# Kernel tuning notes

Hardware: AMD Instinct MI355X
Metric: run time of the kernel (lower is better)

The kernel has to match this reference:

```python
import math
import jax
import jax.numpy as jnp
from jax import lax

D_MODEL = 1024
BATCH = 2
SEQ = 8192
DEPTH = 4

GRID_W = 64
CTX_LEN = 256
D_MIX = D_MODEL
W_GROUP = D_MIX // 4
EPS = 1e-6
CONV_W = 3
ROPE_BASE = 10000.0

ML_HEADS = 4
ML_DH = W_GROUP // ML_HEADS
ML_CHUNK = 64

MLA_HEADS = 4
MLA_NOPE = 64
MLA_ROPE = 32
MLA_V = W_GROUP // MLA_HEADS
MLA_Q_LORA = 256
MLA_KV_LORA = 128
ATTN_BLOCK = 128

SSD_HEADDIM = 64
SSD_HEADS = W_GROUP // SSD_HEADDIM
SSD_GROUPS = 2
SSD_STATE = 128
SSD_CHUNK = 64

S5_GROUP = 16
S5_NGROUPS = W_GROUP // S5_GROUP
S5_STATE = 64

D_FF = 2816

ML_COLS = 4 * W_GROUP + 4 * ML_HEADS
MLA_COLS = MLA_Q_LORA + MLA_KV_LORA + MLA_ROPE
SSD_COLS = 2 * W_GROUP + 2 * SSD_GROUPS * SSD_STATE + 2 * SSD_HEADS
S5_COLS = W_GROUP
P_IN = ML_COLS + MLA_COLS + SSD_COLS + S5_COLS
SPLIT_IN = (ML_COLS, ML_COLS + MLA_COLS, ML_COLS + MLA_COLS + SSD_COLS)


def rmsnorm(x, g):
    x32 = x.astype(jnp.float32)
    y = x32 * lax.rsqrt(jnp.mean(x32 * x32, axis=-1, keepdims=True) + EPS)
    return (y * g.astype(jnp.float32)).astype(x.dtype)


def modulate(h, shift, scale):
    return h * (1 + scale) + shift


def dwconv(x, w, b=None):
    pad = (CONV_W - 1) // 2
    y = lax.conv_general_dilated(x, w[:, None, :].astype(x.dtype), window_strides=(1,),
                                 padding=((pad, pad),), dimension_numbers=('NWC', 'WIO', 'NWC'),
                                 feature_group_count=x.shape[-1])
    return y if b is None else y + b


def axial_rope_tables(n_tokens, dim):
    rows = n_tokens // GRID_W
    row = jnp.broadcast_to(jnp.arange(rows)[:, None], (rows, GRID_W)).reshape(-1).astype(jnp.float32)
    col = jnp.broadcast_to(jnp.arange(GRID_W)[None, :], (rows, GRID_W)).reshape(-1).astype(jnp.float32)
    n_freq = dim // 4
    inv = ROPE_BASE ** (-jnp.arange(n_freq, dtype=jnp.float32) / n_freq)
    ang = jnp.concatenate([row[:, None] * inv, col[:, None] * inv], axis=-1)
    return jnp.cos(ang), jnp.sin(ang)


def apply_rope(x, cos, sin):
    x1, x2 = jnp.split(x.astype(jnp.float32), 2, axis=-1)
    cs, sn = cos[:, None, :], sin[:, None, :]
    return jnp.concatenate([x1 * cs - x2 * sn, x1 * sn + x2 * cs], axis=-1).astype(x.dtype)


def mlstm_chunked(q, k, v, ig, lf, state):
    bsz, nh, T, dh = q.shape
    nc = T // ML_CHUNK

    def to_chunks(a):
        return jnp.moveaxis(a.reshape(a.shape[:2] + (nc, ML_CHUNK) + a.shape[3:]), 2, 0)

    mask = jnp.tril(jnp.ones((ML_CHUNK, ML_CHUNK), dtype=bool))

    def step(carry, blk):
        C, n, m = carry
        qb, kb, vb, ib, fb = blk
        b = jnp.cumsum(fb, axis=-1)
        dmat = jnp.where(mask, b[..., :, None] - b[..., None, :] + ib[..., None, :], -jnp.inf)
        inter = b + m[..., None]
        m_t = jnp.maximum(inter, jnp.max(dmat, axis=-1))
        w_inter = jnp.exp(inter - m_t)
        s = jnp.einsum('bhtd,bhsd->bhts', qb, kb) * jnp.exp(dmat - m_t[..., None])
        num = jnp.einsum('bhts,bhse->bhte', s, vb) + w_inter[..., None] * jnp.einsum('bhtd,bhde->bhte', qb, C)
        den = jnp.sum(s, axis=-1) + w_inter * jnp.einsum('bhtd,bhd->bht', qb, n)
        h = num / jnp.maximum(jnp.abs(den), jnp.exp(-m_t))[..., None]
        b_last = b[..., -1]
        w_log = b_last[..., None] - b + ib
        m_new = jnp.maximum(b_last + m, jnp.max(w_log, axis=-1))
        decay = jnp.exp(b_last + m - m_new)
        w_s = jnp.exp(w_log - m_new[..., None])
        C = decay[..., None, None] * C + jnp.einsum('bhs,bhsd,bhse->bhde', w_s, kb, vb)
        n = decay[..., None] * n + jnp.einsum('bhs,bhsd->bhd', w_s, kb)
        return (C, n, m_new), h

    state, h = lax.scan(step, state, tuple(to_chunks(a) for a in (q, k, v, ig, lf)))
    return jnp.moveaxis(h, 0, 2).reshape(bsz, nh, T, dh), state


def mlstm_mixer(pc, pl, gate_bias, norm_g):
    def prep(p):
        q, k, v, o, g = jnp.split(p, [W_GROUP, 2 * W_GROUP, 3 * W_GROUP, 4 * W_GROUP], axis=-1)
        bsz, T = p.shape[:2]

        def heads(a):
            return jnp.moveaxis(a.astype(jnp.float32).reshape(bsz, T, ML_HEADS, ML_DH), 2, 1)

        g = jnp.moveaxis(g.astype(jnp.float32).reshape(bsz, T, 4, ML_HEADS) + gate_bias, 1, 3)
        return heads(q), heads(k) * ML_DH ** -0.5, heads(v), o, g

    qc, kc, vc, oc, gc = prep(pc)
    ql, kl, vl, ol, gl = prep(pl)
    bsz = pl.shape[0]
    zero = (jnp.zeros((bsz, ML_HEADS, ML_DH, ML_DH), jnp.float32),
            jnp.zeros((bsz, ML_HEADS, ML_DH), jnp.float32),
            jnp.zeros((bsz, ML_HEADS), jnp.float32))
    flip = lambda a: jnp.flip(a, axis=2)
    hc_sum, hl_sum = 0.0, 0.0
    for d in range(2):
        ctx_args = (qc, kc, vc, gc[:, 2 * d], jax.nn.log_sigmoid(gc[:, 2 * d + 1]))
        lat_args = (ql, kl, vl, gl[:, 2 * d], jax.nn.log_sigmoid(gl[:, 2 * d + 1]))
        if d == 1:
            ctx_args = tuple(flip(a) for a in ctx_args)
            lat_args = tuple(flip(a) for a in lat_args)
        hc, st = mlstm_chunked(*ctx_args, zero)
        hl, _ = mlstm_chunked(*lat_args, st)
        if d == 1:
            hc, hl = flip(hc), flip(hl)
        hc_sum = hc_sum + hc
        hl_sum = hl_sum + hl

    def out(h, o):
        bsz_, _, T, _ = h.shape
        h = rmsnorm(jnp.moveaxis(h, 1, 2), norm_g.reshape(ML_HEADS, ML_DH)).reshape(bsz_, T, W_GROUP)
        return (h * jax.nn.sigmoid(o.astype(jnp.float32))).astype(o.dtype)

    return out(hc_sum, oc), out(hl_sum, ol)


def mla_mixer(pc, pl, q_norm, kv_norm, w_uq, w_ukv, cos, sin):
    scale = (MLA_NOPE + MLA_ROPE) ** -0.5

    def project(p, rotate):
        cq, ckv, kr = jnp.split(p, [MLA_Q_LORA, MLA_Q_LORA + MLA_KV_LORA], axis=-1)
        bsz, T = p.shape[:2]
        q = (rmsnorm(cq, q_norm) @ w_uq).reshape(bsz, T, MLA_HEADS, MLA_NOPE + MLA_ROPE)
        kv = (rmsnorm(ckv, kv_norm) @ w_ukv).reshape(bsz, T, MLA_HEADS, MLA_NOPE + MLA_V)
        q_nope, q_rope = jnp.split(q, [MLA_NOPE], axis=-1)
        k_nope, v = jnp.split(kv, [MLA_NOPE], axis=-1)
        kr = kr[:, :, None, :]
        if rotate:
            q_rope = apply_rope(q_rope, cos, sin)
            kr = apply_rope(kr, cos, sin)
        q = jnp.concatenate([q_nope, q_rope], axis=-1)
        k = jnp.concatenate([k_nope, jnp.broadcast_to(kr, k_nope.shape[:-1] + (MLA_ROPE,))], axis=-1)
        return q, k, v

    def attend(q, k, v):
        s = jnp.einsum('bqhd,bkhd->bhqk', q, k).astype(jnp.float32) * scale
        p = jax.nn.softmax(s, axis=-1).astype(v.dtype)
        return jnp.einsum('bhqk,bkhd->bqhd', p, v)

    qc, kc, vc = project(pc, False)
    ql, kl, vl = project(pl, True)
    bsz, Tc = pc.shape[:2]
    T = pl.shape[1]
    yc = attend(qc, kc, vc).reshape(bsz, Tc, W_GROUP)
    k_all = jnp.concatenate([kl, kc], axis=1)
    v_all = jnp.concatenate([vl, vc], axis=1)
    nb = T // ATTN_BLOCK
    qb = jnp.moveaxis(ql.reshape(bsz, nb, ATTN_BLOCK, MLA_HEADS, MLA_NOPE + MLA_ROPE), 1, 0)
    yl = lax.map(lambda qq: attend(qq, k_all, v_all), qb)
    yl = jnp.moveaxis(yl, 0, 1).reshape(bsz, T, W_GROUP)
    return yc, yl


def ssd_chunked(q, k, v, la, S):
    bsz, nh, T, _ = q.shape
    nc = T // SSD_CHUNK

    def to_chunks(a):
        return jnp.moveaxis(a.reshape(a.shape[:2] + (nc, SSD_CHUNK) + a.shape[3:]), 2, 0)

    mask = jnp.tril(jnp.ones((SSD_CHUNK, SSD_CHUNK), dtype=bool))

    def step(S, blk):
        qb, kb, vb, lb = blk
        cs = jnp.cumsum(lb, axis=-1)
        decay = jnp.exp(jnp.where(mask, cs[..., :, None] - cs[..., None, :], -jnp.inf))
        y = jnp.einsum('bhts,bhsp->bhtp', jnp.einsum('bhtn,bhsn->bhts', qb, kb) * decay, vb) \
            + jnp.exp(cs)[..., None] * jnp.einsum('bhtn,bhnp->bhtp', qb, S)
        w_s = jnp.exp(cs[..., -1:] - cs)
        S = jnp.exp(cs[..., -1])[..., None, None] * S + jnp.einsum('bhs,bhsn,bhsp->bhnp', w_s, kb, vb)
        return S, y

    S, y = lax.scan(step, S, tuple(to_chunks(a) for a in (q, k, v, la)))
    return jnp.moveaxis(y, 0, 2).reshape(bsz, nh, T, v.shape[-1]), S


def ssd_mixer(pc, pl, conv_w, conv_b, a_log, dt_bias, d_skip, norm_g):
    gn = SSD_GROUPS * SSD_STATE
    rep = SSD_HEADS // SSD_GROUPS

    def prep(p):
        z, xbc, dt = jnp.split(p, [W_GROUP, 2 * W_GROUP + 2 * gn], axis=-1)
        xbc = jax.nn.silu(dwconv(xbc, conv_w, conv_b)).astype(jnp.float32)
        xs, bm, cm = jnp.split(xbc, [W_GROUP, W_GROUP + gn], axis=-1)
        bsz, T = p.shape[:2]
        xs = jnp.moveaxis(xs.reshape(bsz, T, SSD_HEADS, SSD_HEADDIM), 2, 1)
        bm = jnp.repeat(jnp.moveaxis(bm.reshape(bsz, T, SSD_GROUPS, SSD_STATE), 2, 1), rep, axis=1)
        cm = jnp.repeat(jnp.moveaxis(cm.reshape(bsz, T, SSD_GROUPS, SSD_STATE), 2, 1), rep, axis=1)
        dt = jax.nn.softplus(dt.astype(jnp.float32).reshape(bsz, T, 2, SSD_HEADS) + dt_bias)
        return z, xs, bm, cm, jnp.moveaxis(dt, 1, 3)

    zc, xc, bc, cc, dtc = prep(pc)
    zl, xl, bl, cl, dtl = prep(pl)
    bsz = pl.shape[0]
    zero = jnp.zeros((bsz, SSD_HEADS, SSD_STATE, SSD_HEADDIM), jnp.float32)
    flip = lambda a: jnp.flip(a, axis=2)
    yc = d_skip[:, None, None] * xc
    yl = d_skip[:, None, None] * xl
    for d in range(2):
        A = -jnp.exp(a_log[d])[:, None]
        ctx_args = (cc, bc * dtc[:, d, ..., None], xc, dtc[:, d] * A)
        lat_args = (cl, bl * dtl[:, d, ..., None], xl, dtl[:, d] * A)
        if d == 1:
            ctx_args = tuple(flip(a) for a in ctx_args)
            lat_args = tuple(flip(a) for a in lat_args)
        hc, S = ssd_chunked(*ctx_args, zero)
        hl, _ = ssd_chunked(*lat_args, S)
        if d == 1:
            hc, hl = flip(hc), flip(hl)
        yc = yc + hc
        yl = yl + hl

    def out(y, z):
        bsz_, _, T, _ = y.shape
        y = jnp.moveaxis(y, 1, 2).reshape(bsz_, T, W_GROUP)
        return rmsnorm(y * jax.nn.silu(z.astype(jnp.float32)), norm_g).astype(z.dtype)

# ... rest of the reference not shown
```

## Files before the change

### kernel.hip

```cpp
#include <hip/hip_runtime.h>
#include <hip/hip_cooperative_groups.h>
#include <cstdio>
#include <cstdint>
namespace cg = cooperative_groups;

#ifndef PROBE_MASK
#define PROBE_MASK 63
#endif
#ifndef ZERO_FILL
#define ZERO_FILL 0
#endif
#ifndef MULTI_LAUNCH
#define MULTI_LAUNCH 0
#endif

typedef unsigned short bf16_t;
typedef short bf16x8 __attribute__((ext_vector_type(8)));
typedef float f32x4 __attribute__((ext_vector_type(4)));
typedef unsigned u32x4 __attribute__((ext_vector_type(4)));
typedef unsigned u32x2 __attribute__((ext_vector_type(2)));
#define DI __device__ __forceinline__
#define MFMA16(a, b, c) __builtin_amdgcn_mfma_f32_16x16x32_bf16((a), (b), (c), 0, 0, 0)

constexpr int NB = 2, T = 8192, TC = 256, NL = 4;
// ... 84 lines not shown
}

constexpr int TR_PER_LAYER = 3128, P0_TR = NL * TR_PER_LAYER, P0_MOD = NL * 96, P0_CPX = NLAT * 1024 / 4096, P0_CPC = 512 * 1024 / 4096;
constexpr int P0_ZERO = (int)((WS_NEED - OFF_HY + 65535) / 65536);
constexpr int P0_ITEMS = P0_TR + P0_MOD + P0_CPX + P0_CPC + (ZERO_FILL ? P0_ZERO : 0);

DI void p0_item(const Params& p, int item, char* smem) {
  const int tid = ltid();
  if (item < P0_MOD) {
    const int l = item / 96, cb = item % 96, cl = tid & 63, kq = tid >> 6;
    float* sv = (float*)smem;
    float* red = sv + 3072;
    for (int i = tid; i < 1024; i += 256) { sv[i] = silu_f(p.c[i]); sv[1024 + i] = silu_f(p.c[1024 + i]); sv[2048 + i] = silu_f(p.c_ctx[i]); }
    __syncthreads();
    const int col = cb * 64 + cl; const float* W = p.w_mod + (size_t)l * 1024 * 6144 + col;
    float a0 = 0.f, a1 = 0.f, a2 = 0.f;
#pragma unroll 16
    for (int k = kq * 256; k < kq * 256 + 256; ++k) { const float w = W[(size_t)k * 6144]; a0 += sv[k] * w; a1 += sv[1024 + k] * w; a2 += sv[2048 + k] * w; }
    red[(kq * 3 + 0) * 64 + cl] = a0; red[(kq * 3 + 1) * 64 + cl] = a1; red[(kq * 3 + 2) * 64 + cl] = a2;
    __syncthreads();
    if (tid < 192) {
      const int s = tid >> 6; const float bm = p.b_mod[l * 6144 + col];
      const float v = red[(0 * 3 + s) * 64 + cl] + red[(1 * 3 + s) * 64 + cl] + red[(2 * 3 + s) * 64 + cl] + red[(3 * 3 + s) * 64 + cl] + bm;
      ((float*)(p.ws + OFF_MOD))[(size_t)(l * 3 + s) * 6144 + col] = v;
    }
    __syncthreads();
    return;
  }
  item -= P0_MOD;
  if (item < P0_TR) {
    const int l = item / TR_PER_LAYER; int t = item % TR_PER_LAYER; float* tile = (float*)smem;
    if (t < 704) { tr_tile(p.w_in + (size_t)l * 1024 * 2744, 1024, 2744, (bf16_t*)(p.ws + OFF_WIN) + (size_t)l * 2816 * 1024, nullptr, 0, 0, t / 44, t % 44, tile); return; }
    t -= 704;
    if (t < 24) { tr_tile(p.mla_w_uq + (size_t)l * 256 * 384, 256, 384, (bf16_t*)(p.ws + OFF_WUQ) + (size_t)l * 384 * 256, p.mla_q_norm + l * 256, 0, 256, t / 6, t % 6, tile); return; }
    t -= 24;
    if (t < 16) { tr_tile(p.mla_w_ukv + (size_t)l * 128 * 512, 128, 512, (bf16_t*)(p.ws + OFF_WUKV) + (size_t)l * 512 * 128, p.mla_kv_norm + l * 128, 0, 128, t / 8, t % 8, tile); return; }
    t -= 16;
    if (t < 16) { tr_tile(p.s5_w_glu + (size_t)l * 256 * 256, 256, 256, (bf16_t*)(p.ws + OFF_WGLU) + (size_t)l * 256 * 256, nullptr, 0, 0, t / 4, t % 4, tile); return; }
    t -= 16;
    if (t < 256) { tr_tile(p.w_out + (size_t)l * 1024 * 1024, 1024, 1024, (bf16_t*)(p.ws + OFF_WOUT) + (size_t)l * 1024 * 1024, p.ssd_norm + l * 256, 512, 768, t / 16, t % 16, tile); return; }
    t -= 256;
    if (t < 1408) { tr_tile(p.ffn_w_up + (size_t)l * 1024 * 5632, 1024, 5632, (bf16_t*)(p.ws + OFF_WUP) + (size_t)l * 5632 * 1024, nullptr, 0, 0, t / 88, t % 88, tile, (t % 88) < 44 ? (t % 88) * 128 : ((t % 88) - 44) * 128 + 64); return; }
    t -= 1408;
    tr_tile(p.ffn_w_down + (size_t)l * 2816 * 1024, 2816, 1024, (bf16_t*)(p.ws + OFF_WDN) + (size_t)l * 1024 * 2816, nullptr, 0, 0, t / 16, t % 16, tile);
    return;
  }
  item -= P0_TR;
  if (item >= P0_CPX + P0_CPC) {
    item -= P0_CPX + P0_CPC;
    char* z = p.ws + OFF_HY + (size_t)item * 65536;
    const size_t lim = WS_NEED - OFF_HY - (size_t)item * 65536;
    for (int i = 0; i < 16; ++i) { const size_t o = (size_t)(i * 256 + tid) * 16; if (o < lim) *(u32x4*)(z + o) = (u32x4){0u, 0u, 0u, 0u}; }
    return;
  }
  const float* src; float* dst;
  if (item < P0_CPX) { src = p.x + (size_t)item * 4096; dst = p.xb + (size_t)item * 4096; }
  else { item -= P0_CPX; src = p.ctx + (size_t)item * 4096; dst = (float*)(p.ws + OFF_CTX) + (size_t)item * 4096; }
  for (int i = 0; i < 4; ++i) { const int o = (i * 256 + tid) * 4; *(float4*)(dst + o) = *(const float4*)(src + o); }
}


struct TrD { const float* src; bf16_t* dst; const float* gain; int K, N, glo, ghi, tk, tn, drow0; };
DI TrD tr_desc(const Params& p, int item) {
  const int l = item / TR_PER_LAYER; int t = item % TR_PER_LAYER; TrD d; d.gain = nullptr; d.glo = 0; d.ghi = 0; d.drow0 = -1;
  if (t < 704) { d.src = p.w_in + (size_t)l * 1024 * 2744; d.K = 1024; d.N = 2744; d.dst = (bf16_t*)(p.ws + OFF_WIN) + (size_t)l * 2816 * 1024; d.tk = t / 44; d.tn = t % 44; return d; }
  t -= 704;
  if (t < 24) { d.src = p.mla_w_uq + (size_t)l * 256 * 384; d.K = 256; d.N = 384; d.dst = (bf16_t*)(p.ws + OFF_WUQ) + (size_t)l * 384 * 256; d.gain = p.mla_q_norm + l * 256; d.ghi = 256; d.tk = t / 6; d.tn = t % 6; return d; }
  t -= 24;
  if (t < 16) { d.src = p.mla_w_ukv + (size_t)l * 128 * 512; d.K = 128; d.N = 512; d.dst = (bf16_t*)(p.ws + OFF_WUKV) + (size_t)l * 512 * 128; d.gain = p.mla_kv_norm + l * 128; d.ghi = 128; d.tk = t / 8; d.tn = t % 8; return d; }
  t -= 16;
  if (t < 16) { d.src = p.s5_w_glu + (size_t)l * 256 * 256; d.K = 256; d.N = 256; d.dst = (bf16_t*)(p.ws + OFF_WGLU) + (size_t)l * 256 * 256; d.tk = t / 4; d.tn = t % 4; return d; }
  t -= 16;
  if (t < 256) { d.src = p.w_out + (size_t)l * 1024 * 1024; d.K = 1024; d.N = 1024; d.dst = (bf16_t*)(p.ws + OFF_WOUT) + (size_t)l * 1024 * 1024; d.gain = p.ssd_norm + l * 256; d.glo = 512; d.ghi = 768; d.tk = t / 16; d.tn = t % 16; return d; }
  t -= 256;
  if (t < 1408) { d.src = p.ffn_w_up + (size_t)l * 1024 * 5632; d.K = 1024; d.N = 5632; d.dst = (bf16_t*)(p.ws + OFF_WUP) + (size_t)l * 5632 * 1024; d.tk = t / 88; d.tn = t % 88;
    d.drow0 = d.tn < 44 ? d.tn * 128 : (d.tn - 44) * 128 + 64; return d; }
  t -= 1408;
  d.src = p.ffn_w_down + (size_t)l * 2816 * 1024; d.K = 2816; d.N = 1024; d.dst = (bf16_t*)(p.ws + OFF_WDN) + (size_t)l * 1024 * 2816; d.tk = t / 16; d.tn = t % 16; return d;
}
DI void tr_load(const TrD& d, float4 (&v)[4]) {
  const int tid = ltid(), c4 = tid & 15, rq = tid >> 4;
  const bool vec = (d.N & 3) == 0;
#pragma unroll
  for (int rr = 0; rr < 4; ++rr) {
    const int r = rr * 16 + rq, k = d.tk * 64 + r, n = d.tn * 64 + c4 * 4;
    const float* s = d.src + (size_t)k * d.N + n;
    if (vec && n + 3 < d.N) v[rr] = *(const float4*)s;
    else { v[rr].x = n < d.N ? s[0] : 0.f; v[rr].y = n + 1 < d.N ? s[1] : 0.f; v[rr].z = n + 2 < d.N ? s[2] : 0.f; v[rr].w = n + 3 < d.N ? s[3] : 0.f; }
  }
}
DI void tr_finish(const TrD& d, const float4 (&v)[4], float* tile) {
  const int tid = ltid(), c4 = tid & 15, rq = tid >> 4;
#pragma unroll
  for (int rr = 0; rr < 4; ++rr) {
    const int r = rr * 16 + rq, k = d.tk * 64 + r;
    float4 x = v[rr];
    if (d.gain && k >= d.glo && k < d.ghi) { const float g = d.gain[k - d.glo]; x.x *= g; x.y *= g; x.z *= g; x.w *= g; }
    *(float4*)(tile + r * 68 + c4 * 4) = x;
  }
  __syncthreads();
#pragma unroll
  for (int q = 0; q < 2; ++q) {
    const int id = tid + 256 * q, n = id >> 3, k0 = (id & 7) * 8;
    u32x4 o;
    o.x = pack2(tile[(k0 + 0) * 68 + n], tile[(k0 + 1) * 68 + n]); o.y = pack2(tile[(k0 + 2) * 68 + n], tile[(k0 + 3) * 68 + n]);
    o.z = pack2(tile[(k0 + 4) * 68 + n], tile[(k0 + 5) * 68 + n]); o.w = pack2(tile[(k0 + 6) * 68 + n], tile[(k0 + 7) * 68 + n]);
    *(u32x4*)(d.dst + (size_t)((d.drow0 >= 0 ? d.drow0 : d.tn * 64) + n) * d.K + d.tk * 64 + k0) = o;
  }
  __syncthreads();
}
DI void p0_transposes(const Params& p, char* smem) {
  float* tile = (float*)smem;
  int t = blockIdx.x;
  if (t >= P0_TR) return;
  TrD d = tr_desc(p, t); float4 v[4]; tr_load(d, v);
  for (;;) {
    const int t1 = t + gridDim.x; const bool has = t1 < P0_TR;
    TrD d1 = d; float4 v1[4];
    if (has) { d1 = tr_desc(p, t1); tr_load(d1, v1); }
    tr_finish(d, v, tile);
    if (!has) break;
    d = d1; t = t1;
#pragma unroll
    for (int i = 0; i < 4; ++i) v[i] = v1[i];
  }
}

DI void norm_item(const Params& p, int l, int which, int item) {
  const int lane = ltid() & 63, w = __builtin_amdgcn_readfirstlane(ltid() >> 6), row = item * 4 + w;
  const float* x = row < NLAT ? p.xb + (size_t)row * 1024 : (const float*)(p.ws + OFF_CTX) + (size_t)(row - NLAT) * 1024;
  float4 v[4]; float ss = 0.f;
#pragma unroll
  for (int i = 0; i < 4; ++i) { v[i] = *(const float4*)(x + (i * 64 + lane) * 4); ss += v[i].x * v[i].x + v[i].y * v[i].y + v[i].z * v[i].z + v[i].w * v[i].w; }
  ss = wave_sum(ss);
  const float rstd = rsqrtf(ss * (1.f / 1024.f) + 1e-6f);
  const int s = row < NLAT ? row / T : 2;
  const float* g = (which ? p.norm2 : p.norm1) + l * 1024;
  const float* md = (const float*)(p.ws + OFF_MOD) + (size_t)(l * 3 + s) * 6144 + (which ? 3072 : 0);
  bf16_t* H = (bf16_t*)(p.ws + OFF_HY) + (size_t)row * 1024;
#pragma unroll
  for (int i = 0; i < 4; ++i) {
    const int k = (i * 64 + lane) * 4;
    const float4 g4 = *(const float4*)(g + k), sh = *(const float4*)(md + k), sc = *(const float4*)(md + 1024 + k);
    u32x2 o; o.x = pack2(v[i].x * rstd * g4.x * (1.f + sc.x) + sh.x, v[i].y * rstd * g4.y * (1.f + sc.y) + sh.y);
    o.y = pack2(v[i].z * rstd * g4.z * (1.f + sc.z) + sh.z, v[i].w * rstd * g4.w * (1.f + sc.w) + sh.w);
    *(u32x2*)(H + k) = o;
  }
}

DI u32x4 scale_bf8(u32x4 q, float s) {
  q.x = pack2(bflo(q.x) * s, bfhi(q.x) * s); q.y = pack2(bflo(q.y) * s, bfhi(q.y) * s);
  q.z = pack2(bflo(q.z) * s, bfhi(q.z) * s); q.w = pack2(bflo(q.w) * s, bfhi(q.w) * s); return q;
}
#define GEMM_STEP(AR, BR, KT)                                                                                         \
  {                                                                                                                   \
    if (AMODE == 1 && (KT) >= 8 && (KT) < 12) {                                                                       \
      _Pragma("unroll") for (int i = 0; i < 4; ++i) AR[i] = scale_bf8(AR[i], rs[i]);                                  \
    }                                                                                                                 \
    _Pragma("unroll") for (int i = 0; i < 4; ++i) { *(u32x4*)(As + (r0 + 32 * i) * 72 + cc * 8) = AR[i]; *(u32x4*)(Bs + (r0 + 32 * i) * 72 + cc * 8) = BR[i]; } \
    __syncthreads();                                                                                                  \
    if ((KT) + 2 < nk) {                                                                                              \
      _Pragma("unroll") for (int i = 0; i < 4; ++i) { AR[i] = *(const u32x4*)((CLAMP ? apx[i] : ap + i * astep) + ((KT) + 2) * 64); BR[i] = *(const u32x4*)(bp + i * bstep + ((KT) + 2) * 64); } \
    }                                                                                                                 \
    __builtin_amdgcn_sched_barrier(0);                                                                                \
    _Pragma("unroll") for (int ks = 0; ks < 2; ++ks) {                                                                \
      bf16x8 af[4], bfr[4];                                                                                           \
      _Pragma("unroll") for (int i = 0; i < 4; ++i) { af[i] = ld_frag(As + (64 * wm + 16 * i + l15) * 72 + ks * 32 + g4 * 8); bfr[i] = ld_frag(Bs + (64 * wn + 16 * i + l15) * 72 + ks * 32 + g4 * 8); } \
      _Pragma("unroll") for (int i = 0; i < 4; ++i)                                                                   \
        _Pragma("unroll") for (int j = 0; j < 4; ++j) acc[i][j] = MFMA16(bfr[j], af[i], acc[i][j]);                   \
    }                                                                                                                 \
    __syncthreads();                                                                                                  \
  }
template <int AMODE, int STAGE, class Epi, int CLAMP = 0>
DI void gemm_tile(const bf16_t* __restrict__ A, int lda, const bf16_t* __restrict__ Bt, int ldb, int K, int m0, int n0, char* smem, const float* ssq, Epi epi, int rlo = 0, int rhi = 0) {
  bf16_t* As = (bf16_t*)smem; bf16_t* Bs = As + 128 * 72;
  const int tid = ltid(), lane = tid & 63, w = __builtin_amdgcn_readfirstlane(tid >> 6), wm = w >> 1, wn = w & 1, l15 = lane & 15, g4 = lane >> 4;
  u32x4 ar0[4], br0[4], ar1[4], br1[4]; float rs[4];
  const int r0 = tid >> 3, cc = tid & 7;
  const bf16_t* ap = A + (size_t)(m0 + r0) * lda + cc * 8;
  const bf16_t* bp = Bt + (size_t)(n0 + r0) * ldb + cc * 8;
  const size_t astep = (size_t)32 * lda, bstep = (size_t)32 * ldb;
  const bf16_t* apx[4];
  if (CLAMP) {
#pragma unroll
    for (int i = 0; i < 4; ++i) { int r = m0 + r0 + 32 * i; r = r < rlo ? rlo : (r > rhi ? rhi : r); apx[i] = A + (size_t)r * lda + cc * 8; }
  }
  if (AMODE == 1) {
#pragma unroll
    for (int i = 0; i < 4; ++i) { const float* q = ssq + (m0 + r0 + 32 * i); rs[i] = rsqrtf((q[0] + q[NROW] + q[2 * NROW] + q[3 * NROW]) * (1.f / 256.f) + 1e-6f); }
  }
  f32x4 acc[4][4];
#pragma unroll
  for (int i = 0; i < 4; ++i)
#pragma unroll
    for (int j = 0; j < 4; ++j) acc[i][j] = (f32x4){0.f, 0.f, 0.f, 0.f};
  const int nk = K >> 6;
#pragma unroll
  for (int i = 0; i < 4; ++i) { ar0[i] = *(const u32x4*)(CLAMP ? apx[i] : ap + i * astep); br0[i] = *(const u32x4*)(bp + i * bstep); }
#pragma unroll
  for (int i = 0; i < 4; ++i) { ar1[i] = *(const u32x4*)((CLAMP ? apx[i] : ap + i * astep) + 64); br1[i] = *(const u32x4*)(bp + i * bstep + 64); }
  for (int kt = 0; kt < nk; kt += 2) {
    GEMM_STEP(ar0, br0, kt)
    GEMM_STEP(ar1, br1, kt + 1)
  }
  if (STAGE == 2) {
    float* Tf = (float*)smem;
#pragma unroll
    for (int h = 0; h < 2; ++h) {
      if (wm == h) {
#pragma unroll
        for (int i = 0; i < 4; ++i)
#pragma unroll
          for (int j = 0; j < 4; ++j) *(f32x4*)(Tf + (16 * i + l15) * 132 + 64 * wn + 16 * j + 4 * g4) = acc[i][j];
      }
      __syncthreads();
#pragma unroll
      for (int q = 0; q < 8; ++q) { const int id = tid + 256 * q, r = id >> 5, c = id & 31; epi(m0 + 64 * h + r, n0 + c * 4, *(const f32x4*)(Tf + r * 132 + c * 4)); }
      __syncthreads();
    }
    return;
  }
#pragma unroll
  for (int i = 0; i < 4; ++i)
#pragma unroll
    for (int j = 0; j < 4; ++j) epi(m0 + 64 * wm + 16 * i + l15, n0 + 64 * wn + 16 * j + 4 * g4, acc[i][j]);
}

DI void store_bf4(bf16_t* dst, f32x4 v) { u32x2 o; o.x = pack2(v[0], v[1]); o.y = pack2(v[2], v[3]); *(u32x2*)dst = o; }

DI void gemm_in_item(const Params& p, int l, int item, char* smem) {
  const int mtile = item / 22, nt = item % 22;
  int seq0, slen, ti;
  if (mtile < 132) { seq0 = (mtile / 66) * T; slen = T; ti = mtile % 66; }
  else { const int j = mtile - 132; seq0 = NLAT + (j / 3) * TC; slen = TC; ti = j % 3; }
  const int m0 = seq0 + 126 * ti - 1, n0 = nt * 128;
  bf16_t* P = (bf16_t*)(p.ws + OFF_P); float* GML = (float*)(p.ws + OFF_GML); float* DTR = (float*)(p.ws + OFF_DTR);
  bf16_t* Ts = (bf16_t*)smem;
  auto epi = [&](int row, int col, f32x4 v) {
    const int lr = row - m0, t = 126 * ti - 1 + lr;
    store_bf4(Ts + lr * 136 + (col - n0), v);
    if (lr >= 1 && lr <= 126 && t < slen) {
      if (col >= 1024 && col < 1040) *(f32x4*)(GML + (size_t)row * 16 + (col - 1024)) = v;
      if (col >= 2480 && col < 2488) *(f32x4*)(DTR + (size_t)row * 8 + (col - 2480)) = v;
    }
  };
  gemm_tile<0, 0, decltype(epi), 1>((const bf16_t*)(p.ws + OFF_HY), 1024, (const bf16_t*)(p.ws + OFF_WIN) + (size_t)l * 2816 * 1024, 1024, 1024, m0, n0, smem, nullptr, epi, seq0, seq0 + slen - 1);
  __syncthreads();
  {
    const int tid = ltid();
    const float* cw = p.ssd_conv_w + (size_t)l * 3 * 768; const float* cb = p.ssd_conv_b + l * 768;
#pragma unroll
    for (int q = 0; q < 8; ++q) {
      const int id = tid + 256 * q, lr = 1 + (id >> 4), c8 = (id & 15) * 8, t = 126 * ti - 1 + lr, col = n0 + c8;
      if (id < 2016 && t < slen) {
        u32x4 o = *(const u32x4*)(Ts + lr * 136 + c8);
        if (col >= C_XBC && col < C_XBC + 768) {
          const int ch = col - C_XBC;
          const u32x4 z = {0u, 0u, 0u, 0u};
          const u32x4 pm = t > 0 ? *(const u32x4*)(Ts + (lr - 1) * 136 + c8) : z, nx = t + 1 < slen ? *(const u32x4*)(Ts + (lr + 1) * 136 + c8) : z;
          const float a[8] = {bflo(pm.x), bfhi(pm.x), bflo(pm.y), bfhi(pm.y), bflo(pm.z), bfhi(pm.z), bflo(pm.w), bfhi(pm.w)};
          const float m[8] = {bflo(o.x), bfhi(o.x), bflo(o.y), bfhi(o.y), bflo(o.z), bfhi(o.z), bflo(o.w), bfhi(o.w)};
          const float n[8] = {bflo(nx.x), bfhi(nx.x), bflo(nx.y), bfhi(nx.y), bflo(nx.z), bfhi(nx.z), bflo(nx.w), bfhi(nx.w)};
          float r[8];
#pragma unroll
          for (int j = 0; j < 8; ++j) r[j] = silu_f(cb[ch + j] + cw[ch + j] * a[j] + cw[768 + ch + j] * m[j] + cw[1536 + ch + j] * n[j]);
          o.x = pack2(r[0], r[1]); o.y = pack2(r[2], r[3]); o.z = pack2(r[4], r[5]); o.w = pack2(r[6], r[7]);
        }
        *(u32x4*)(P + (size_t)(seq0 + t) * PINP + col) = o;
      }
    }
  }
  __syncthreads();
}

DI void tile_rstd(const bf16_t* P, int m0, int col0, int ncols, float* rst) {
  const int tid = ltid(), r = tid >> 1, hf = tid & 1, n = ncols >> 1;
  const bf16_t* src = P + (size_t)(m0 + r) * PINP + col0 + hf * n;
  float ss = 0.f;
  for (int c = 0; c < n; c += 8) { const u32x4 q = *(const u32x4*)(src + c);
    ss += bflo(q.x) * bflo(q.x) + bfhi(q.x) * bfhi(q.x) + bflo(q.y) * bflo(q.y) + bfhi(q.y) * bfhi(q.y) + bflo(q.z) * bflo(q.z) + bfhi(q.z) * bfhi(q.z) + bflo(q.w) * bflo(q.w) + bfhi(q.w) * bfhi(q.w); }
  ss += __shfl_xor(ss, 1);
  if (hf == 0) rst[r] = rsqrtf(ss / (float)ncols + 1e-6f);
  __syncthreads();
}
DI void qproj_item(const Params& p, int l, int item, char* smem) {
  const int mt = item / 3, nt = item % 3; const bf16_t* P = (const bf16_t*)(p.ws + OFF_P);
  float* rst = (float*)(smem + 36864);
  tile_rstd(P, mt * 128, C_CQ, 256, rst);
  bf16_t* Q = (bf16_t*)(p.ws + OFF_QRAW);
  gemm_tile<0, 0>(P + C_CQ, PINP, (const bf16_t*)(p.ws + OFF_WUQ) + (size_t)l * 384 * 256, 256, 256, mt * 128, nt * 128, smem, nullptr,
               [&](int row, int col, f32x4 v) { const float r = rst[row - mt * 128]; store_bf4(Q + (size_t)row * 384 + col, v * r); });
  __syncthreads();
}
DI void kvproj_item(const Params& p, int l, int item, char* smem) {
  const int mt = item / 4, nt = item % 4; const bf16_t* P = (const bf16_t*)(p.ws + OFF_P);
  float* rst = (float*)(smem + 36864);
  tile_rstd(P, mt * 128, C_CKV, 128, rst);
  bf16_t* KH = (bf16_t*)(p.ws + OFF_KH); bf16_t* VT = (bf16_t*)(p.ws + OFF_VT);
  gemm_tile<0, 0>(P + C_CKV, PINP, (const bf16_t*)(p.ws + OFF_WUKV) + (size_t)l * 512 * 128, 128, 128, mt * 128, nt * 128, smem, nullptr,
               [&](int row, int col, f32x4 v) {
                 const float r = rst[row - mt * 128]; v = v * r;
                 const int hh = col >> 7, dd = col & 127;
                 int b, tpos; if (row < NLAT) { b = row / T; tpos = row % T; } else { b = (row - NLAT) / TC; tpos = T + (row - NLAT) % TC; }
                 if (dd < 64) store_bf4(KH + ((size_t)(b * 4 + hh) * TALL + tpos) * 64 + dd, v);
                 else {
                   bf16_t* vp = VT + ((size_t)(b * 4 + hh) * 64 + (dd - 64)) * TALL + tpos;
                   vp[0] = f2bf(v[0]); vp[TALL] = f2bf(v[1]); vp[2 * TALL] = f2bf(v[2]); vp[3 * TALL] = f2bf(v[3]);
                 }
               });
  __syncthreads();
}
DI void rope_cs(int t, int i, float& cs, float& sn) {
  const int pos = (i < 8) ? (t >> 6) : (t & 63); const int f = i & 7;
  const float inv = exp2f(-(float)f * (13.287712379549449f / 8.f));
  const float ang = (float)pos * inv;
  cs = cosf(ang); sn = sinf(ang);
}
DI void ropek_item(const Params& p, int item) {
  const int row = item * 256 + ltid();
  const bf16_t* src = (const bf16_t*)(p.ws + OFF_P) + (size_t)row * PINP + C_KR;
  u32x4 q[4];
#pragma unroll
  for (int i = 0; i < 4; ++i) q[i] = *(const u32x4*)(src + i * 8);
  float v[32];
#pragma unroll
  for (int i = 0; i < 4; ++i) { v[i * 8 + 0] = bflo(q[i].x); v[i * 8 + 1] = bfhi(q[i].x); v[i * 8 + 2] = bflo(q[i].y); v[i * 8 + 3] = bfhi(q[i].y);
    v[i * 8 + 4] = bflo(q[i].z); v[i * 8 + 5] = bfhi(q[i].z); v[i * 8 + 6] = bflo(q[i].w); v[i * 8 + 7] = bfhi(q[i].w); }
  int b, tpos;
  if (row < NLAT) {
    b = row / T; tpos = row % T;
#pragma unroll
    for (int i = 0; i < 16; ++i) { float cs, sn; rope_cs(tpos, i, cs, sn); const float x1 = v[i], x2 = v[i + 16]; v[i] = x1 * cs - x2 * sn; v[i + 16] = x1 * sn + x2 * cs; }
  } else { b = (row - NLAT) / TC; tpos = T + (row - NLAT) % TC; }
  u32x4 o[4];
#pragma unroll
  for (int i = 0; i < 4; ++i) { o[i].x = pack2(v[i * 8], v[i * 8 + 1]); o[i].y = pack2(v[i * 8 + 2], v[i * 8 + 3]); o[i].z = pack2(v[i * 8 + 4], v[i * 8 + 5]); o[i].w = pack2(v[i * 8 + 6], v[i * 8 + 7]); }
  bf16_t* dst = (bf16_t*)(p.ws + OFF_KR) + ((size_t)b * TALL + tpos) * 32;
#pragma unroll
  for (int i = 0; i < 4; ++i) *(u32x4*)(dst + i * 8) = o[i];
}

DI void attn_item(const Params& p, int item, char* smem) {
  const int tid = ltid(), lane = tid & 63, w = __builtin_amdgcn_readfirstlane(tid >> 6), l15 = lane & 15, g4 = lane >> 4;
  int b, h, qt, latent;
  if (item < 512) { latent = 1; qt = item & 63; h = (item >> 6) & 3; b = item >> 8; }
  else { latent = 0; const int i2 = item - 512; qt = i2 & 1; h = (i2 >> 1) & 3; b = i2 >> 3; }
  const int qrow0 = latent ? b * T + qt * 128 : NLAT + b * TC + qt * 128;
  bf16_t* Qs = (bf16_t*)smem;
  bf16_t* Ks = (bf16_t*)smem;
  bf16_t* Vs = Ks + 64 * 104;
  const bf16_t* Qraw = (const bf16_t*)(p.ws + OFF_QRAW);
  const float qscale = 0.10206207261596577f * 1.4426950408889634f;
  for (int id = tid; id < 1280; id += 256) {
    const int r = id / 10, cc = id % 10;
    const bf16_t* src = Qraw + (size_t)(qrow0 + r) * 384 + h * 96 + cc * 8;
    const u32x4 q = *(const u32x4*)src;
    float a[8] = {bflo(q.x), bfhi(q.x), bflo(q.y), bfhi(q.y), bflo(q.z), bfhi(q.z), bflo(q.w), bfhi(q.w)};
    if (cc < 8) {
      u32x4 o; o.x = pack2(a[0] * qscale, a[1] * qscale); o.y = pack2(a[2] * qscale, a[3] * qscale); o.z = pack2(a[4] * qscale, a[5] * qscale); o.w = pack2(a[6] * qscale, a[7] * qscale);
      *(u32x4*)(Qs + r * 104 + cc * 8) = o;
    } else {
      const u32x4 q2 = *(const u32x4*)(src + 16);
      float c2[8] = {bflo(q2.x), bfhi(q2.x), bflo(q2.y), bfhi(q2.y), bflo(q2.z), bfhi(q2.z), bflo(q2.w), bfhi(q2.w)};
      float o1[8], o2[8];
#pragma unroll
      for (int j = 0; j < 8; ++j) {
        float cs = 1.f, sn = 0.f;
        if (latent) rope_cs(qt * 128 + r, (cc - 8) * 8 + j, cs, sn);
        o1[j] = (a[j] * cs - c2[j] * sn) * qscale; o2[j] = (a[j] * sn + c2[j] * cs) * qscale;
      }
      u32x4 o; o.x = pack2(o1[0], o1[1]); o.y = pack2(o1[2], o1[3]); o.z = pack2(o1[4], o1[5]); o.w = pack2(o1[6], o1[7]);
      *(u32x4*)(Qs + r * 104 + cc * 8) = o;
      o.x = pack2(o2[0], o2[1]); o.y = pack2(o2[2], o2[3]); o.z = pack2(o2[4], o2[5]); o.w = pack2(o2[6], o2[7]);
      *(u32x4*)(Qs + r * 104 + cc * 8 + 16) = o;
    }
  }
  __syncthreads();
  bf16x8 qf[2][3];
#pragma unroll
  for (int qs = 0; qs < 2; ++qs)
#pragma unroll
    for (int ks = 0; ks < 3; ++ks) qf[qs][ks] = ld_frag(Qs + (32 * w + 16 * qs + l15) * 104 + ks * 32 + g4 * 8);
  __syncthreads();
  const int kt0 = latent ? 0 : 128, kt1 = 132;
  const bf16_t* Kg = (const bf16_t*)(p.ws + OFF_KH) + (size_t)(b * 4 + h) * TALL * 64;
  const bf16_t* Rg = (const bf16_t*)(p.ws + OFF_KR) + (size_t)b * TALL * 32;
  const bf16_t* Vg = (const bf16_t*)(p.ws + OFF_VT) + (size_t)(b * 4 + h) * 64 * TALL;
  u32x4 kr[3], vr[2];
  const int ve0 = tid >> 3, vc = tid & 7;
  {
    kr[0] = *(const u32x4*)(Kg + (size_t)kt0 * 4096 + tid * 8); kr[1] = *(const u32x4*)(Kg + (size_t)kt0 * 4096 + (tid + 256) * 8);
    kr[2] = *(const u32x4*)(Rg + (size_t)kt0 * 2048 + tid * 8);
#pragma unroll
    for (int i = 0; i < 2; ++i) vr[i] = *(const u32x4*)(Vg + (size_t)(ve0 + 32 * i) * TALL + kt0 * 64 + vc * 8);
  }
  float mrun[2] = {0.f, 0.f}, lsum[2] = {0.f, 0.f};
  f32x4 O[4][2];
#pragma unroll
  for (int es = 0; es < 4; ++es)
#pragma unroll
    for (int qs = 0; qs < 2; ++qs) O[es][qs] = (f32x4){0.f, 0.f, 0.f, 0.f};
  constexpr int KVB = 64 * 104 + 64 * 72;
  {
#pragma unroll
    for (int i = 0; i < 2; ++i) { const int id = tid + 256 * i; *(u32x4*)(Ks + (id >> 3) * 104 + (id & 7) * 8) = kr[i]; }
    *(u32x4*)(Ks + (tid >> 2) * 104 + 64 + (tid & 3) * 8) = kr[2];
#pragma unroll
    for (int i = 0; i < 2; ++i) *(u32x4*)(Vs + (ve0 + 32 * i) * 72 + vc * 8) = vr[i];
    if (kt0 + 1 < kt1) {
      kr[0] = *(const u32x4*)(Kg + (size_t)(kt0 + 1) * 4096 + tid * 8); kr[1] = *(const u32x4*)(Kg + (size_t)(kt0 + 1) * 4096 + (tid + 256) * 8);
      kr[2] = *(const u32x4*)(Rg + (size_t)(kt0 + 1) * 2048 + tid * 8);
#pragma unroll
      for (int i = 0; i < 2; ++i) vr[i] = *(const u32x4*)(Vg + (size_t)(ve0 + 32 * i) * TALL + (kt0 + 1) * 64 + vc * 8);
    }
    __syncthreads();
  }
  for (int kt = kt0; kt < kt1; ++kt) {
    const int cur = (kt - kt0) & 1;
    const bf16_t* Kc = Ks + cur * KVB; const bf16_t* Vc = Vs + cur * KVB;
    bf16_t* Kn = Ks + (cur ^ 1) * KVB; bf16_t* Vn = Vs + (cur ^ 1) * KVB;
    if (kt + 1 < kt1) {
#pragma unroll
      for (int i = 0; i < 2; ++i) { const int id = tid + 256 * i; *(u32x4*)(Kn + (id >> 3) * 104 + (id & 7) * 8) = kr[i]; }
      *(u32x4*)(Kn + (tid >> 2) * 104 + 64 + (tid & 3) * 8) = kr[2];
#pragma unroll
      for (int i = 0; i < 2; ++i) *(u32x4*)(Vn + (ve0 + 32 * i) * 72 + vc * 8) = vr[i];
    }
    if (kt + 2 < kt1) {
      kr[0] = *(const u32x4*)(Kg + (size_t)(kt + 2) * 4096 + tid * 8); kr[1] = *(const u32x4*)(Kg + (size_t)(kt + 2) * 4096 + (tid + 256) * 8);
      kr[2] = *(const u32x4*)(Rg + (size_t)(kt + 2) * 2048 + tid * 8);
#pragma unroll
      for (int i = 0; i < 2; ++i) vr[i] = *(const u32x4*)(Vg + (size_t)(ve0 + 32 * i) * TALL + (kt + 2) * 64 + vc * 8);
    }
    __builtin_amdgcn_sched_barrier(0);
    f32x4 sa[4][2];
#pragma unroll
    for (int kb = 0; kb < 4; ++kb)
#pragma unroll
      for (int qs = 0; qs < 2; ++qs) { const float nm = -mrun[qs]; sa[kb][qs] = (f32x4){nm, nm, nm, nm}; }
#pragma unroll
    for (int ks = 0; ks < 3; ++ks)
#pragma unroll
      for (int kb = 0; kb < 4; ++kb) {
        const bf16x8 a = ld_frag(Kc + (16 * kb + l15) * 104 + ks * 32 + g4 * 8);
#pragma unroll
        for (int qs = 0; qs < 2; ++qs) sa[kb][qs] = MFMA16(a, qf[qs][ks], sa[kb][qs]);
      }
    bf16x8 pf[2][2];
    float dl[2];
// ... 566 lines not shown
               [&](int row, int col, f32x4 v) {
                 const int s = row < NLAT ? row / T : 2;
                 const f32x4 gt = *(const f32x4*)(MOD + (size_t)(l * 3 + s) * 6144 + 5120 + col);
                 float* xp = row < NLAT ? p.xb + (size_t)row * 1024 + col : (float*)(p.ws + OFF_CTX) + (size_t)(row - NLAT) * 1024 + col;
                 *(f32x4*)xp = *(f32x4*)xp + gt * v;
               });
}
DI void final_item(const Params& p, int item) {
  const int lane = ltid() & 63, w = __builtin_amdgcn_readfirstlane(ltid() >> 6), row = item * 4 + w;
  float* x = p.xb + (size_t)row * 1024;
  float4 v[4]; float ss = 0.f;
#pragma unroll
  for (int i = 0; i < 4; ++i) { v[i] = *(const float4*)(x + (i * 64 + lane) * 4); ss += v[i].x * v[i].x + v[i].y * v[i].y + v[i].z * v[i].z + v[i].w * v[i].w; }
  ss = wave_sum(ss);
  const float rstd = rsqrtf(ss * (1.f / 1024.f) + 1e-6f);
#pragma unroll
  for (int i = 0; i < 4; ++i) {
    const int k = (i * 64 + lane) * 4; const float4 g = *(const float4*)(p.final_norm + k);
    float4 o; o.x = v[i].x * rstd * g.x; o.y = v[i].y * rstd * g.y; o.z = v[i].z * rstd * g.z; o.w = v[i].w * rstd * g.w;
    *(float4*)(x + k) = o;
  }
}

constexpr int PPL = 10;
constexpr int N_PHASES = 2 + NL * PPL;
#define FOR_ITEMS(n) for (int it = blockIdx.x; it < (n); it += gridDim.x)

DI void run_phase(const Params& p, int ph, char* smem) {
  if (ph == 0) {
    FOR_ITEMS(P0_MOD) p0_item(p, it, smem);
    p0_transposes(p, smem);
    for (int it = P0_MOD + P0_TR + blockIdx.x; it < P0_ITEMS; it += gridDim.x) p0_item(p, it, smem);
    return;
  }
  if (ph == N_PHASES - 1) { FOR_ITEMS(NLAT / 4) final_item(p, it); return; }
  const int l = (ph - 1) / PPL, k = (ph - 1) % PPL;
  const int mtiles = (l == NL - 1) ? 128 : 132;
  switch (k) {
    case 0: FOR_ITEMS(NROW / 4) norm_item(p, l, 0, it); break;
    case 1: FOR_ITEMS(138 * 22) gemm_in_item(p, l, it, smem); break;
    case 2: FOR_ITEMS(2112) s5_p1(p, l, it, smem); break;
    case 3: {
      constexpr int n0 = 2112, n1 = n0 + 2112, n2 = n1 + 528, n3 = n2 + 396, n5 = n3 + 66;
      FOR_ITEMS(n5 + 16) {
        if (it < n0) ssd_p1(p, l, it, smem);
        else if (it < n1) mlstm_p1(p, l, it - n0, smem);
        else if (it < n2) kvproj_item(p, l, it - n1, smem);
        else if (it < n3) qproj_item(p, l, it - n2, smem);
        else if (it < n5) ropek_item(p, it - n3);
        else s5_p2(p, l, it - n5);
      }
    } break;
    case 4: {
      constexpr int n0 = 528, n1 = n0 + 512, n2 = n1 + 260;
      FOR_ITEMS(n2) { if (it < n0) s5_p3(p, l, it, smem); else if (it < n1) ssd_p2(p, it - n0); else mlstm_p2(p, it - n1); }
    } break;
    case 5: {
      constexpr int n0 = 528, n2 = n0 + 1056, n3x = n2 + 1056, n3 = n3x + 264;
      const bool late = blockIdx.x >= (gridDim.x >> 1);
      if (!late) { FOR_ITEMS(n0) attn_item(p, it, smem); }
      FOR_ITEMS(n3) {
        if (it < n0) continue;
        if (it < n2) ssd_p3(p, l, it - n0, smem);
        else if (it < n3x) mlstm_p3(p, l, it - n2, smem);
        else glu_item(p, l, it - n3x, smem);
      }
      if (late) { FOR_ITEMS(n0) attn_item(p, it, smem); }
    } break;
    case 6: FOR_ITEMS(mtiles * 8) outproj_item(p, l, it, smem); break;
    case 7: FOR_ITEMS(mtiles * 32) norm_item(p, l, 1, it); break;
    case 8: FOR_ITEMS(((l == NL - 1) ? 132 : 138) * 44) ffnup_item(p, l, it, smem); break;
    case 9: FOR_ITEMS(mtiles * 8) ffndown_item(p, l, it, smem); break;
  }
}

#ifndef HASH_LO
#define HASH_LO OFF_MOD
#define HASH_HI WS_NEED
#endif
#ifndef PROBE_N
#define PROBE_N 0
#endif
DI void hash_dump(const Params& p) {
  const size_t NOUT = (size_t)NLAT * 1024, nw = (HASH_HI - HASH_LO) / 4;
  const unsigned* wsw = (const unsigned*)(p.ws + HASH_LO);
  for (size_t i = (size_t)blockIdx.x * 256 + threadIdx.x; i < NOUT; i += (size_t)gridDim.x * 256) {
    unsigned h = 12345u;
    for (size_t j = i; j < nw; j += NOUT) h = h * 1664525u + wsw[j];
    p.xb[i] = (float)(h & 0xFFFFFFu);
  }
}

#define XB_TMO      128
#define XB_XCNT(j)  (256  + 64 * (j))
#define XB_XSUB(j)  (1280 + 64 * (j))
#define XB_XGEN(j)  (2304 + 64 * (j))
#define XB_TOP      3328
#define XB_TOPGEN   3392
#define XCD_BAR_WORDS 3456
#define XB_SPIN_CAP (1u << 22)
#define LAS __attribute__((address_space(3)))
DI unsigned xb_ld(unsigned* p) { return __hip_atomic_load(p, __ATOMIC_RELAXED, __HIP_MEMORY_SCOPE_AGENT); }
DI unsigned xb_add(unsigned* p, unsigned v) { return __hip_atomic_fetch_add(p, v, __ATOMIC_RELAXED, __HIP_MEMORY_SCOPE_AGENT); }
DI unsigned xb_xcc_id() { return (unsigned)__builtin_amdgcn_s_getreg((3 << 11) | 20) & 0xFu; }
#define XB_SPIN(cond, bar) do { unsigned _sp = 0; while (cond) { __builtin_amdgcn_s_sleep(1); \
    if ((++_sp & 255u) == 0u) { if (xb_ld(&(bar)[XB_TMO])) break; if (_sp > XB_SPIN_CAP) { atomicAdd(&(bar)[XB_TMO], 1u); break; } } } } while (0)
struct XcdBarrier { unsigned* bar; unsigned x; volatile LAS unsigned* st; };
DI XcdBarrier xcd_barrier_post(unsigned* bar, volatile LAS unsigned* st) {
  XcdBarrier b; b.bar = bar; b.x = xb_xcc_id(); b.st = st;
  if (threadIdx.x == 0) (void)xb_add(&bar[XB_XCNT(b.x)], 1u);
  return b;
}
DI void xcd_barrier_complete(unsigned* bar, unsigned x, unsigned& nloc, unsigned& nx) {
  const unsigned G = gridDim.x;
  unsigned sum, cnt, mine, sp = 0u;
  for (;;) {
    sum = 0u; cnt = 0u; mine = 0u;
#pragma unroll
    for (unsigned j = 0; j < 16; ++j) { const unsigned c = xb_ld(&bar[XB_XCNT(j)]); sum += c; cnt += (c > 0u) ? 1u : 0u; mine = (j == x) ? c : mine; }
    if (sum == G) break;
    __builtin_amdgcn_s_sleep(1);
    if ((++sp & 255u) == 0u) { if (xb_ld(&bar[XB_TMO])) break; if (sp > XB_SPIN_CAP) { atomicAdd(&bar[XB_TMO], 1u); break; } }
  }
  nloc = mine > 0u ? mine : 1u; nx = cnt > 0u ? cnt : 1u;
}
DI void xcd_barrier(const XcdBarrier& b) {
  asm volatile("s_waitcnt vmcnt(0)" ::: "memory");
  __syncthreads();
  if (threadIdx.x == 0) {
    unsigned* bar = b.bar;
    __builtin_amdgcn_s_waitcnt(0);
    unsigned nloc = b.st[0], nx = b.st[1];
    if (nloc == 0u) { xcd_barrier_complete(bar, b.x, nloc, nx); b.st[0] = nloc; b.st[1] = nx; }
    const unsigned old = xb_add(&bar[XB_XSUB(b.x)], 1u);
    const unsigned gen = old / nloc;
    if (old + 1u == (gen + 1u) * nloc) {
      __builtin_amdgcn_fence(__ATOMIC_RELEASE, "agent");
      asm volatile("s_waitcnt vmcnt(0)" ::: "memory");
      const unsigned og = xb_add(&bar[XB_TOP], 1u);
      const unsigned tg = og / nx;
      if (og + 1u == (tg + 1u) * nx) xb_add(&bar[XB_TOPGEN], 1u);
      else XB_SPIN(xb_ld(&bar[XB_TOPGEN]) == tg, bar);
      __builtin_amdgcn_fence(__ATOMIC_ACQUIRE, "agent");
      xb_add(&bar[XB_XGEN(b.x)], 1u);
      asm volatile("s_waitcnt vmcnt(0)" ::: "memory");
    } else {
      XB_SPIN(xb_ld(&bar[XB_XGEN(b.x)]) == gen, bar);
      __builtin_amdgcn_fence(__ATOMIC_ACQUIRE, "agent");
      asm volatile("s_waitcnt vmcnt(0)" ::: "memory");
    }
  }
  __syncthreads();
}
constexpr int SMEM_BYTES = 59392;
__global__ void __launch_bounds__(256, 2) trunk_fwd(Params p) {
  __shared__ __attribute__((aligned(16))) char smem[SMEM_BYTES];
  __shared__ uint4 xb_words;
  cg::grid_group grid = cg::this_grid();
  if (threadIdx.x == 0) xb_words = make_uint4(0u, 0u, 0u, 0u);
  __syncthreads();
  XcdBarrier xb = xcd_barrier_post((unsigned*)(p.ws + OFF_BAR), (volatile LAS unsigned*)&xb_words);
  for (int ph = p.ph_lo; ph < p.ph_hi; ++ph) {
    run_phase(p, ph, smem);
    if (ph + 1 < p.ph_hi) { if (ph == p.ph_lo) grid.sync(); else xcd_barrier(xb); }
  }
}

__global__ void __launch_bounds__(256) hash_kernel(Params p) { hash_dump(p); }

extern "C" void kernel_launch(void* const* d_in, const int* in_sizes, int n_in, void* d_out, int out_size, void* d_ws, size_t ws_size, hipStream_t stream) {
  static int grid_blocks = 0;
  if (!grid_blocks) {
    int dev = 0, cus = 0, per_cu = 0;
    hipGetDevice(&dev);
    hipDeviceGetAttribute(&cus, hipDeviceAttributeMultiprocessorCount, dev);
    hipOccupancyMaxActiveBlocksPerMultiprocessor(&per_cu, trunk_fwd, 256, 0);
    if (per_cu > 2) per_cu = 2;
    grid_blocks = cus * per_cu;
  }
  if (ws_size < OFF_BAR + XCD_BAR_WORDS * 4) { fprintf(stderr, "workspace too small: %zu < %zu\n", ws_size, (size_t)WS_NEED); return; }
  Params p{};
  const float** fp = (const float**)&p;
  for (int i = 0; i < 35; ++i) fp[i] = (const float*)d_in[i];
  p.xb = (float*)d_out; p.ws = (char*)d_ws;
#if MULTI_LAUNCH
#if PROBE_N
  for (int ph = 0; ph < PROBE_N; ++ph) { p.ph_lo = ph; p.ph_hi = ph + 1; hipLaunchKernelGGL(trunk_fwd, dim3(grid_blocks), dim3(256), 0, stream, p); }
  hipLaunchKernelGGL(hash_kernel, dim3(grid_blocks), dim3(256), 0, stream, p);
#else
  for (int ph = 0; ph < N_PHASES; ++ph) { p.ph_lo = ph; p.ph_hi = ph + 1; hipLaunchKernelGGL(trunk_fwd, dim3(grid_blocks), dim3(256), 0, stream, p); }
#endif
#else
  p.ph_lo = 0; p.ph_hi = N_PHASES;
  hipMemsetAsync((char*)d_ws + OFF_BAR, 0, XCD_BAR_WORDS * 4, stream);
  void* args[] = {&p};
  hipError_t e = hipLaunchCooperativeKernel((void*)trunk_fwd, dim3(grid_blocks), dim3(256), args, 0, stream);
  if (e != hipSuccess) fprintf(stderr, "cooperative launch failed: %s (grid %d)\n", hipGetErrorString(e), grid_blocks);
#endif
}
```

Before: 6.518 ms.

## Double-buffer GEMM LDS tiles to drop one barrier per k-step

```diff
diff --git a/kernel.hip b/kernel.hip
--- a/kernel.hip
+++ b/kernel.hip
@@ -260,20 +260,23 @@
   q.x = pack2(bflo(q.x) * s, bfhi(q.x) * s); q.y = pack2(bflo(q.y) * s, bfhi(q.y) * s);
   q.z = pack2(bflo(q.z) * s, bfhi(q.z) * s); q.w = pack2(bflo(q.w) * s, bfhi(q.w) * s); return q;
 }
-#define GEMM_STEP(AR, BR, KT)                                                                                         \
+#define GEMM_STEP(AR, BR, KT, CUR)                                                                                    \
   {                                                                                                                   \
-    if (AMODE == 1 && (KT) >= 8 && (KT) < 12) {                                                                       \
-      _Pragma("unroll") for (int i = 0; i < 4; ++i) AR[i] = scale_bf8(AR[i], rs[i]);                                  \
+    bf16_t* Aw = As + (1 - (CUR)) * GBUF; bf16_t* Bw = Aw + 128 * 72;                                                 \
+    const bf16_t* Ac = As + (CUR) * GBUF; const bf16_t* Bc = Ac + 128 * 72;                                           \
+    if ((KT) + 1 < nk) {                                                                                              \
+      if (AMODE == 1 && (KT) + 1 >= 8 && (KT) + 1 < 12) {                                                             \
+        _Pragma("unroll") for (int i = 0; i < 4; ++i) AR[i] = scale_bf8(AR[i], rs[i]);                                \
+      }                                                                                                               \
+      _Pragma("unroll") for (int i = 0; i < 4; ++i) { *(u32x4*)(Aw + (r0 + 32 * i) * 72 + cc * 8) = AR[i]; *(u32x4*)(Bw + (r0 + 32 * i) * 72 + cc * 8) = BR[i]; } \
     }                                                                                                                 \
-    _Pragma("unroll") for (int i = 0; i < 4; ++i) { *(u32x4*)(As + (r0 + 32 * i) * 72 + cc * 8) = AR[i]; *(u32x4*)(Bs + (r0 + 32 * i) * 72 + cc * 8) = BR[i]; } \
-    __syncthreads();                                                                                                  \
-    if ((KT) + 2 < nk) {                                                                                              \
-      _Pragma("unroll") for (int i = 0; i < 4; ++i) { AR[i] = *(const u32x4*)((CLAMP ? apx[i] : ap + i * astep) + ((KT) + 2) * 64); BR[i] = *(const u32x4*)(bp + i * bstep + ((KT) + 2) * 64); } \
+    if ((KT) + 3 < nk) {                                                                                              \
+      _Pragma("unroll") for (int i = 0; i < 4; ++i) { AR[i] = *(const u32x4*)((CLAMP ? apx[i] : ap + i * astep) + ((KT) + 3) * 64); BR[i] = *(const u32x4*)(bp + i * bstep + ((KT) + 3) * 64); } \
     }                                                                                                                 \
     __builtin_amdgcn_sched_barrier(0);                                                                                \
     _Pragma("unroll") for (int ks = 0; ks < 2; ++ks) {                                                                \
       bf16x8 af[4], bfr[4];                                                                                           \
-      _Pragma("unroll") for (int i = 0; i < 4; ++i) { af[i] = ld_frag(As + (64 * wm + 16 * i + l15) * 72 + ks * 32 + g4 * 8); bfr[i] = ld_frag(Bs + (64 * wn + 16 * i + l15) * 72 + ks * 32 + g4 * 8); } \
+      _Pragma("unroll") for (int i = 0; i < 4; ++i) { af[i] = ld_frag(Ac + (64 * wm + 16 * i + l15) * 72 + ks * 32 + g4 * 8); bfr[i] = ld_frag(Bc + (64 * wn + 16 * i + l15) * 72 + ks * 32 + g4 * 8); } \
       _Pragma("unroll") for (int i = 0; i < 4; ++i)                                                                   \
         _Pragma("unroll") for (int j = 0; j < 4; ++j) acc[i][j] = MFMA16(bfr[j], af[i], acc[i][j]);                   \
     }                                                                                                                 \
@@ -305,11 +308,19 @@
   const int nk = K >> 6;
 #pragma unroll
   for (int i = 0; i < 4; ++i) { ar0[i] = *(const u32x4*)(CLAMP ? apx[i] : ap + i * astep); br0[i] = *(const u32x4*)(bp + i * bstep); }
+  constexpr int GBUF = 2 * 128 * 72;
 #pragma unroll
   for (int i = 0; i < 4; ++i) { ar1[i] = *(const u32x4*)((CLAMP ? apx[i] : ap + i * astep) + 64); br1[i] = *(const u32x4*)(bp + i * bstep + 64); }
+#pragma unroll
+  for (int i = 0; i < 4; ++i) { *(u32x4*)(As + (r0 + 32 * i) * 72 + cc * 8) = ar0[i]; *(u32x4*)(Bs + (r0 + 32 * i) * 72 + cc * 8) = br0[i]; }
+  if (2 < nk) {
+#pragma unroll
+    for (int i = 0; i < 4; ++i) { ar0[i] = *(const u32x4*)((CLAMP ? apx[i] : ap + i * astep) + 128); br0[i] = *(const u32x4*)(bp + i * bstep + 128); }
+  }
+  __syncthreads();
   for (int kt = 0; kt < nk; kt += 2) {
-    GEMM_STEP(ar0, br0, kt)
-    GEMM_STEP(ar1, br1, kt + 1)
+    GEMM_STEP(ar1, br1, kt, 0)
+    GEMM_STEP(ar0, br0, kt + 1, 1)
   }
   if (STAGE == 2) {
     float* Tf = (float*)smem;
@@ -393,7 +404,7 @@
 }
 DI void qproj_item(const Params& p, int l, int item, char* smem) {
   const int mt = item / 3, nt = item % 3; const bf16_t* P = (const bf16_t*)(p.ws + OFF_P);
-  float* rst = (float*)(smem + 36864);
+  float* rst = (float*)(smem + 73728);
   tile_rstd(P, mt * 128, C_CQ, 256, rst);
   bf16_t* Q = (bf16_t*)(p.ws + OFF_QRAW);
   gemm_tile<0, 0>(P + C_CQ, PINP, (const bf16_t*)(p.ws + OFF_WUQ) + (size_t)l * 384 * 256, 256, 256, mt * 128, nt * 128, smem, nullptr,
@@ -402,7 +413,7 @@
 }
 DI void kvproj_item(const Params& p, int l, int item, char* smem) {
   const int mt = item / 4, nt = item % 4; const bf16_t* P = (const bf16_t*)(p.ws + OFF_P);
-  float* rst = (float*)(smem + 36864);
+  float* rst = (float*)(smem + 73728);
   tile_rstd(P, mt * 128, C_CKV, 128, rst);
   bf16_t* KH = (bf16_t*)(p.ws + OFF_KH); bf16_t* VT = (bf16_t*)(p.ws + OFF_VT);
   gemm_tile<0, 0>(P + C_CKV, PINP, (const bf16_t*)(p.ws + OFF_WUKV) + (size_t)l * 512 * 128, 128, 128, mt * 128, nt * 128, smem, nullptr,
@@ -1275,9 +1286,9 @@
   }
   __syncthreads();
 }
-constexpr int SMEM_BYTES = 59392;
+constexpr int SMEM_BYTES = 73728 + 512;
 __global__ void __launch_bounds__(256, 2) trunk_fwd(Params p) {
-  __shared__ __attribute__((aligned(16))) char smem[SMEM_BYTES];
+  extern __shared__ __attribute__((aligned(16))) char smem[];
   __shared__ uint4 xb_words;
   cg::grid_group grid = cg::this_grid();
   if (threadIdx.x == 0) xb_words = make_uint4(0u, 0u, 0u, 0u);
@@ -1297,7 +1308,8 @@
     int dev = 0, cus = 0, per_cu = 0;
     hipGetDevice(&dev);
     hipDeviceGetAttribute(&cus, hipDeviceAttributeMultiprocessorCount, dev);
-    hipOccupancyMaxActiveBlocksPerMultiprocessor(&per_cu, trunk_fwd, 256, 0);
+    if (hipFuncSetAttribute((const void*)trunk_fwd, hipFuncAttributeMaxDynamicSharedMemorySize, SMEM_BYTES) != hipSuccess) fprintf(stderr, "hipFuncSetAttribute(%d B LDS) failed\n", SMEM_BYTES);
+    hipOccupancyMaxActiveBlocksPerMultiprocessor(&per_cu, trunk_fwd, 256, SMEM_BYTES);
     if (per_cu > 2) per_cu = 2;
     grid_blocks = cus * per_cu;
   }
@@ -1317,7 +1329,7 @@
   p.ph_lo = 0; p.ph_hi = N_PHASES;
   hipMemsetAsync((char*)d_ws + OFF_BAR, 0, XCD_BAR_WORDS * 4, stream);
   void* args[] = {&p};
-  hipError_t e = hipLaunchCooperativeKernel((void*)trunk_fwd, dim3(grid_blocks), dim3(256), args, 0, stream);
+  hipError_t e = hipLaunchCooperativeKernel((void*)trunk_fwd, dim3(grid_blocks), dim3(256), args, SMEM_BYTES, stream);
   if (e != hipSuccess) fprintf(stderr, "cooperative launch failed: %s (grid %d)\n", hipGetErrorString(e), grid_blocks);
 #endif
 }
```

Measured after the change: 6.437 ms. Within noise of the previous version (-1.2%).
